# Kernel optimization log

Measured on AMD Instinct MI355X. Metric: run time of the kernel, lower is better.

The kernel has to match this reference:

```python
"""Hybrid YOCO-style decoder trunk (causal).

Layers 0..DEPTH//2-1: pre-RMSNorm RetNet retention (multi-scale per-head decay,
chunkwise-recurrent form, rotary on q/k, per-head RMS group norm, swish output gate)
+ residual, then pre-RMSNorm SwiGLU + residual.
After the last retention layer (including its SwiGLU) one shared K/V is produced from
RMSNorm(residual) and reused by every later layer.
Layers DEPTH//2..DEPTH-1: pre-RMSNorm LongNet dilated sliding-window attention with three
head groups (window, dilation) = (128,1), (512,4), (2048,16), keys gathered by stride,
T5 relative-position bias (one table shared by all attention layers), group outputs merged
per head slot weighted by their softmax denominators (exp of log-sum-exp), + residual,
then pre-RMSNorm SwiGLU + residual. Final RMSNorm.

Input x: (BATCH, SEQ, D_MODEL) float32. Output: (BATCH, SEQ, D_MODEL).
"""
import jax, jax.numpy as jnp
from jax import lax
import numpy as np

D_MODEL = 2048
BATCH = 2
SEQ = 8192
DEPTH = 4

N_RET_LAYERS = DEPTH // 2
N_ATT_LAYERS = DEPTH - N_RET_LAYERS

RET_HEADS = 8
RET_QK_DIM = D_MODEL // RET_HEADS
RET_V_DIM = 2 * RET_QK_DIM
RET_CHUNK = 128
ROPE_BASE = 10000.0

DIL_CONFIGS = ((128, 1), (512, 4), (2048, 16))
N_GROUPS = len(DIL_CONFIGS)
ATT_HEAD_DIM = 128
ATT_HEADS = D_MODEL // ATT_HEAD_DIM
REL_BUCKETS = 32
REL_MAX_DIST = 2048
FFN_DIM = -(-8 * D_MODEL // (3 * 256)) * 256
NORM_EPS = 1e-6
NEG_INF = -1e30


def _rms(x, g):
    xf = x.astype(jnp.float32)
    y = xf * lax.rsqrt(jnp.mean(xf * xf, axis=-1, keepdims=True) + NORM_EPS)
    return (y * g.astype(jnp.float32)).astype(x.dtype)


def _swiglu(h, w_in, w_out):
    z = h @ w_in
    return (jax.nn.silu(z[..., :FFN_DIM]) * z[..., FFN_DIM:]) @ w_out


def _rope(t, cos, sin):
    half = t.shape[-1] // 2
    t1, t2 = t[..., :half], t[..., half:]
    return jnp.concatenate([t1 * cos - t2 * sin, t2 * cos + t1 * sin], axis=-1)


def _retention(q, k, v):
    B_, S_, H_, dk = q.shape
    dv = v.shape[-1]
    C = RET_CHUNK
    N = S_ // C
    log_g = np.log(1.0 - 2.0 ** (-5.0 - np.arange(H_))).astype(np.float32)
    idx = np.arange(C)
    diff = idx[:, None] - idx[None, :]
    dmask = np.where(diff[None] >= 0, np.exp(log_g[:, None, None] * np.maximum(diff, 0)[None]), 0.0)
    q_dec = np.exp(log_g[None, :] * (idx[:, None] + 1))
    k_dec = np.exp(log_g[None, :] * (C - 1 - idx)[:, None])
    c_dec = np.exp(log_g * C)
    dmask = jnp.asarray(dmask, dtype=q.dtype)
    q_dec = jnp.asarray(q_dec, dtype=q.dtype)
    k_dec = jnp.asarray(k_dec, dtype=q.dtype)
    c_dec = jnp.asarray(c_dec, dtype=q.dtype)

    def chunks(t):
        return jnp.moveaxis(t.reshape(B_, N, C, H_, t.shape[-1]), 1, 0)

    def step(R, inp):
        qc, kc, vc = inp
        s = jnp.einsum('bihd,bjhd->bhij', qc, kc) * dmask
        inner = jnp.einsum('bhij,bjhe->bihe', s, vc)
        cross = jnp.einsum('bihd,bhde->bihe', qc, R) * q_dec[None, :, :, None]
        R = R * c_dec[None, :, None, None] + jnp.einsum('bjhd,bjhe->bhde', kc * k_dec[None, :, :, None], vc)
        return R, inner + cross

    R0 = jnp.zeros((B_, H_, dk, dv), q.dtype)
    _, y = lax.scan(step, R0, (chunks(q), chunks(k), chunks(v)))
    return jnp.moveaxis(y, 0, 1).reshape(B_, S_, H_, dv)


def _retention_layer(h, w_in, w_out):
    B_, S_, _ = h.shape
    nq = RET_HEADS * RET_QK_DIM
    nv = RET_HEADS * RET_V_DIM
    z = h @ w_in
    q = z[..., :nq].reshape(B_, S_, RET_HEADS, RET_QK_DIM)
    k = z[..., nq:2 * nq].reshape(B_, S_, RET_HEADS, RET_QK_DIM) * (RET_QK_DIM ** -0.5)
    v = z[..., 2 * nq:2 * nq + nv].reshape(B_, S_, RET_HEADS, RET_V_DIM)
    g = z[..., 2 * nq + nv:]
    inv = (1.0 / ROPE_BASE ** np.linspace(0.0, 1.0, RET_QK_DIM // 2)).astype(np.float32)
    ang = jnp.arange(S_, dtype=jnp.float32)[:, None] * jnp.asarray(inv)[None, :]
    cos = jnp.cos(ang)[:, None, :].astype(h.dtype)
    sin = jnp.sin(ang)[:, None, :].astype(h.dtype)
    y = _retention(_rope(q, cos, sin), _rope(k, cos, sin), v)
    yf = y.astype(jnp.float32)
    y = (yf * lax.rsqrt(jnp.mean(yf * yf, axis=-1, keepdims=True) + NORM_EPS)).astype(h.dtype)
    y = y.reshape(B_, S_, nv) * jax.nn.silu(g)
    return y @ w_out


def _t5_bucket(dist):
    n = np.maximum(dist, 0)
    max_exact = REL_BUCKETS // 2
    large = max_exact + (np.log(np.maximum(n, 1) / max_exact) / np.log(REL_MAX_DIST / max_exact)
                         * (REL_BUCKETS - max_exact)).astype(np.int32)
    large = np.minimum(large, REL_BUCKETS - 1)
    return np.where(n < max_exact, n, large).astype(np.int32)


def _to_strided(t, d, blk):
    B_, S_, H_, E_ = t.shape
    L = S_ // d
    nb = -(-L // blk)
    t = t.reshape(B_, L, d, H_, E_).transpose(0, 2, 1, 3, 4)
    t = jnp.pad(t, ((0, 0), (0, 0), (0, nb * blk - L), (0, 0), (0, 0)))
    return t.reshape(B_, d, nb, blk, H_, E_)


def _from_strided(t, S_):
    B_, d, nb, blk = t.shape[:4]
    rest = t.shape[4:]
    t = t.reshape((B_, d, nb * blk) + rest)[:, :, :S_ // d]
    t = jnp.moveaxis(t, 1, 2)
    return t.reshape((B_, S_) + rest)


def _band(t):
    prev = jnp.pad(t[:, :, :-1], ((0, 0), (0, 0), (1, 0), (0, 0), (0, 0), (0, 0)))
    return jnp.concatenate([prev, t], axis=3)


def _shared_kv(x, g_kv, w_kv, rel_bias):
    B_, S_, _ = x.shape
    kv = (_rms(x, g_kv) @ w_kv).reshape(B_, S_, 2, N_GROUPS, ATT_HEADS, ATT_HEAD_DIM)
    shared, patterns = [], []
    for gi, (window, d) in enumerate(DIL_CONFIGS):
        blk = window // d
        nb = -(-(S_ // d) // blk)
        kb = _to_strided(kv[:, :, 0, gi], d, blk)
        vb = _to_strided(kv[:, :, 1, gi], d, blk)
        i = np.arange(blk)[:, None]
        c = np.arange(2 * blk)[None, :]
        delta = blk + i - c
        band = (delta >= 0) & (delta <= blk)
        bucket = _t5_bucket(np.maximum(delta, 0) * d)
        table_g = rel_bias[:, gi * ATT_HEADS:(gi + 1) * ATT_HEADS].astype(jnp.float32)
        bias = jnp.moveaxis(table_g[bucket], -1, 0)
        mask = band[None] & ((np.arange(nb)[:, None, None] > 0) | (c >= blk)[None])
        shared.append((kb, vb))
        patterns.append((bias, jnp.asarray(mask)))
    return shared, patterns


def _dilated_group(q, kb, vb, bias, mask, d):
    S_ = q.shape[1]
    blk = kb.shape[3]
    qb = _to_strided(q, d, blk)
    kband = _band(kb)
    vband = _band(vb)
    s = jnp.einsum('brnihe,brnjhe->brnhij', qb, kband).astype(jnp.float32) * (ATT_HEAD_DIM ** -0.5) + bias
    s = jnp.where(mask[None, None, :, None], s, NEG_INF)
    m = jnp.max(s, axis=-1, keepdims=True)
    p = jnp.exp(s - m)
    den = jnp.sum(p, axis=-1, keepdims=True)
    o = jnp.einsum('brnhij,brnjhe->brnihe', (p / den).astype(vb.dtype), vband)
    lse = jnp.moveaxis((m + jnp.log(den))[..., 0], 3, 4)
    return _from_strided(o, S_), _from_strided(lse, S_)


def _dilated_layer(h, w_q, w_out, shared, patterns):
    B_, S_, _ = h.shape
    q = (h @ w_q).reshape(B_, S_, N_GROUPS, ATT_HEADS, ATT_HEAD_DIM)
    outs, lses = [], []
    for gi, (window, d) in enumerate(DIL_CONFIGS):
        kb, vb = shared[gi]
        bias, mask = patterns[gi]
        o, lse = _dilated_group(q[:, :, gi], kb, vb, bias, mask, d)
        outs.append(o)
        lses.append(lse)
    wts = jax.nn.softmax(jnp.stack(lses, axis=0), axis=0)
    o = jnp.einsum('gbsh,gbshe->bshe', wts.astype(h.dtype), jnp.stack(outs, axis=0))
    return o.reshape(B_, S_, ATT_HEADS * ATT_HEAD_DIM) @ w_out


def setup_inputs(seed: int = 0) -> dict:
    key = jax.random.key(seed)
    ks = jax.random.split(key, 13)
    res = (2.0 * DEPTH) ** -0.5
    nq = RET_HEADS * RET_QK_DIM
    nv = RET_HEADS * RET_V_DIM
    natt = N_GROUPS * ATT_HEADS * ATT_HEAD_DIM

    def nrm(k, shape, fan_in, scale=1.0):
        return jax.random.normal(k, shape, jnp.float32) * (scale * fan_in ** -0.5)

    def gain(k, shape):
        return 1.0 + 0.05 * jax.random.normal(k, shape, jnp.float32)

    return {
        "x": jax.random.normal(ks[0], (BATCH, SEQ, D_MODEL), jnp.float32),
        "g_mix": gain(ks[1], (DEPTH, D_MODEL)),
        "g_ffn": gain(ks[2], (DEPTH, D_MODEL)),
        "w_ret_in": nrm(ks[3], (N_RET_LAYERS, D_MODEL, 2 * nq + 2 * nv), D_MODEL),
        "w_ret_out": nrm(ks[4], (N_RET_LAYERS, nv, D_MODEL), nv, res),
        "g_kv": gain(ks[5], (D_MODEL,)),
        "w_kv": nrm(ks[6], (D_MODEL, 2 * natt), D_MODEL),
        "w_att_q": nrm(ks[7], (N_ATT_LAYERS, D_MODEL, natt), D_MODEL),
        "w_att_out": nrm(ks[8], (N_ATT_LAYERS, ATT_HEADS * ATT_HEAD_DIM, D_MODEL), ATT_HEADS * ATT_HEAD_DIM, res),
        "rel_bias": 0.1 * jax.random.normal(ks[9], (REL_BUCKETS, N_GROUPS * ATT_HEADS), jnp.float32),
        "w_ffn_in": nrm(ks[10], (DEPTH, D_MODEL, 2 * FFN_DIM), D_MODEL),
        "w_ffn_out": nrm(ks[11], (DEPTH, FFN_DIM, D_MODEL), FFN_DIM, res),
        "g_final": gain(ks[12], (D_MODEL,)),
    }


def reference(x, g_mix, g_ffn, w_ret_in, w_ret_out, g_kv, w_kv, w_att_q, w_att_out, rel_bias, w_ffn_in, w_ffn_out, g_final):
    shared, patterns = None, None
    for l in range(DEPTH):
        if l < N_RET_LAYERS:
            x = x + _retention_layer(_rms(x, g_mix[l]), w_ret_in[l], w_ret_out[l])
        else:
            if l == N_RET_LAYERS:
                shared, patterns = _shared_kv(x, g_kv, w_kv, rel_bias)
            j = l - N_RET_LAYERS
            x = x + _dilated_layer(_rms(x, g_mix[l]), w_att_q[j], w_att_out[j], shared, patterns)
        x = x + _swiglu(_rms(x, g_ffn[l]), w_ffn_in[l], w_ffn_out[l])
    return _rms(x, g_final)
```

## Files before the change

### kernel.hip

```cpp
#include <hip/hip_runtime.h>
#include <cstdio>
#include <cstdint>
#include <cmath>

#ifndef MK_N_LAUNCHES
#define MK_N_LAUNCHES 1
#endif


#ifndef REP_P0
#define REP_P0 1
#endif
#ifndef REP_RS
#define REP_RS 1
#endif
#ifndef REP_RO
#define REP_RO 1
#endif
#ifndef REP_AT
#define REP_AT 1
#endif
#ifndef REP_MG
#define REP_MG 1
#endif
// ... 276 lines not shown
                    if (xb) { u32x4 hw; hw.x = pk2bf(x0[0], x0[1]); hw.y = pk2bf(x0[2], x0[3]); hw.z = pk2bf(x1[0], x1[1]); hw.w = pk2bf(x1[2], x1[3]); *(u32x4*)(xb + off + bj * HALF) = hw; }
                    sq += (x0[0] * x0[0] + x0[1] * x0[1]) + (x0[2] * x0[2] + x0[3] * x0[3]) + (x1[0] * x1[0] + x1[1] * x1[1]) + (x1[2] * x1[2] + x1[3] * x1[3]); }
                sq += __shfl_xor(sq, 16); sq += __shfl_xor(sq, 32);
                sqv[ai][m] = sq; }
#pragma unroll
        for (int ai = 0; ai < 2; ++ai) { const float v = (fq == 0) ? sqv[ai][0] : (fq == 1) ? sqv[ai][1] : (fq == 2) ? sqv[ai][2] : sqv[ai][3];
            __hip_atomic_fetch_add(ssn + (row0 + ai * HALF + 16 * fq), v, __ATOMIC_RELAXED, __HIP_MEMORY_SCOPE_AGENT); }
    }
};
}

constexpr size_t MiB = 1u << 20;
constexpr size_t WS_CTL = 0, CTL_ZERO_BYTES = 2 * MiB;
constexpr int CW_TMO = 0, CW_BAR = 4096;
constexpr size_t CTL_SS = 65536;
constexpr size_t WS_COS = 2 * MiB, WS_SIN = 6 * MiB, WS_BIAS = 10 * MiB, WS_LSE = 11 * MiB;
constexpr size_t WS_W_RETIN = 16 * MiB, WS_W_RETOUT = 112 * MiB, WS_W_KV = 144 * MiB, WS_W_Q = 192 * MiB, WS_W_ATTOUT = 240 * MiB, WS_W_FFNIN = 256 * MiB, WS_W_FFNOUT = 432 * MiB;
constexpr size_t WS_X16 = 520 * MiB;
constexpr size_t WS_Z16 = 584 * MiB, WS_STATE = 968 * MiB, WS_Y = 1224 * MiB, WS_HID_RET = 584 * MiB;
constexpr size_t WS_KV = 584 * MiB, WS_QATT = 968 * MiB, WS_OG = 1160 * MiB, WS_O16 = 1160 * MiB, WS_HID_ATT = 1160 * MiB;
constexpr size_t WS_XB16 = 1032 * MiB;
constexpr size_t WS_END = 1352 * MiB;
constexpr int BIAS_PITCH = 132;

constexpr int RING_BYTES = 131072, LDS_BYTES = 147456, LDSCTL_OFF = LDS_BYTES - 512, MISC_OFF = LDSCTL_OFF + 320, NWAVES = 8;

#define RLX_AGENT __ATOMIC_RELAXED, __HIP_MEMORY_SCOPE_AGENT
#define LDS_WAIT() asm volatile("s_waitcnt lgkmcnt(0)" ::: "memory")
#define VM_WAIT() asm volatile("s_waitcnt vmcnt(0)" ::: "memory")

#define XB_TMO      128
#define XB_XCNT(j)  (256  + 64 * (j))
#define XB_XSUB(j)  (1280 + 64 * (j))
#define XB_XGEN(j)  (2304 + 64 * (j))
#define XB_TOP      3328
#define XB_TOPGEN   3392
#define XCD_BAR_WORDS 3456
#define XB_SPIN_CAP (1u << 18)
__device__ __forceinline__ unsigned xb_ld(unsigned* p)              { return __hip_atomic_load(p, __ATOMIC_RELAXED, __HIP_MEMORY_SCOPE_AGENT); }
__device__ __forceinline__ unsigned xb_add(unsigned* p, unsigned v) { return __hip_atomic_fetch_add(p, v, __ATOMIC_RELAXED, __HIP_MEMORY_SCOPE_AGENT); }
__device__ __forceinline__ unsigned xb_xcc_id() { return (unsigned)__builtin_amdgcn_s_getreg((3 << 11) | 20) & 0xFu; }
#define XB_SPIN(cond, bar) do { unsigned _sp = 0; while (cond) { __builtin_amdgcn_s_sleep(1); \
    if ((++_sp & 255u) == 0u) { if (xb_ld(&(bar)[XB_TMO])) break; if (_sp > XB_SPIN_CAP) { atomicAdd(&(bar)[XB_TMO], 1u); break; } } } } while (0)
struct XcdBarrier { unsigned* bar; unsigned x; volatile LAS unsigned* st; };
__device__ __forceinline__ XcdBarrier xcd_barrier_post(unsigned* bar, volatile LAS unsigned* st) {
    XcdBarrier b; b.bar = bar; b.x = xb_xcc_id(); b.st = st;
    if (threadIdx.x == 0) (void)xb_add(&bar[XB_XCNT(b.x)], 1u);
    return b;
}
__device__ __forceinline__ void xcd_barrier_complete(unsigned* bar, unsigned x, unsigned& nloc, unsigned& nx) {
    const unsigned G = gridDim.x * gridDim.y * gridDim.z;
    unsigned sum, cnt, mine, sp = 0u;
    for (;;) {
        sum = 0u; cnt = 0u; mine = 0u;
#pragma unroll
        for (unsigned j = 0; j < 16; ++j) { const unsigned c = xb_ld(&bar[XB_XCNT(j)]); sum += c; cnt += (c > 0u) ? 1u : 0u; mine = (j == x) ? c : mine; }
        if (sum == G) break;
        __builtin_amdgcn_s_sleep(1);
        if ((++sp & 255u) == 0u) { if (xb_ld(&bar[XB_TMO])) break; if (sp > XB_SPIN_CAP) { atomicAdd(&bar[XB_TMO], 1u); break; } }
    }
    nloc = mine > 0u ? mine : 1u; nx = cnt > 0u ? cnt : 1u;
}
__device__ __forceinline__ void xcd_barrier(const XcdBarrier& b) {
    asm volatile("s_waitcnt vmcnt(0)" ::: "memory");
    __syncthreads();
    if (threadIdx.x == 0) {
        unsigned* bar = b.bar;
        __builtin_amdgcn_s_waitcnt(0);
        unsigned nloc = b.st[0], nx = b.st[1];
        if (nloc == 0u) { xcd_barrier_complete(bar, b.x, nloc, nx); b.st[0] = nloc; b.st[1] = nx; }
        const unsigned old = xb_add(&bar[XB_XSUB(b.x)], 1u);
        const unsigned gen = old / nloc;
        if (old + 1u == (gen + 1u) * nloc) {
            __builtin_amdgcn_fence(__ATOMIC_RELEASE, "agent");
            asm volatile("s_waitcnt vmcnt(0)" ::: "memory");
            const unsigned og = xb_add(&bar[XB_TOP], 1u);
            const unsigned tg = og / nx;
            if (og + 1u == (tg + 1u) * nx) xb_add(&bar[XB_TOPGEN], 1u);
            else XB_SPIN(xb_ld(&bar[XB_TOPGEN]) == tg, bar);
            __builtin_amdgcn_fence(__ATOMIC_ACQUIRE, "agent");
            xb_add(&bar[XB_XGEN(b.x)], 1u);
            asm volatile("s_waitcnt vmcnt(0)" ::: "memory");
        } else {
            XB_SPIN(xb_ld(&bar[XB_XGEN(b.x)]) == gen, bar);
            __builtin_amdgcn_fence(__ATOMIC_ACQUIRE, "agent");
            asm volatile("s_waitcnt vmcnt(0)" ::: "memory");
        }
    }
    __syncthreads();
}

__device__ __forceinline__ float wave_sum(float v) {
#pragma unroll
    for (int o = 1; o < 64; o <<= 1) v += __shfl_xor(v, o);
    return v;
}
constexpr int TP = 272, TILE_B = 128 * TP;
__device__ __forceinline__ void tile_load(u32x4 (&r)[4], const f16* src, unsigned stride_bytes, int tid) {
    const unsigned vo = (unsigned)(tid >> 4) * stride_bytes + (unsigned)(tid & 15) * 16u;
#pragma unroll
    for (int i = 0; i < 4; ++i) r[i] = *(const u32x4*)(((const char*)src + (size_t)i * 32u * stride_bytes) + vo);
}
template <int P = TP>
__device__ __forceinline__ void tile_store(LAS unsigned char* buf, const u32x4 (&r)[4], int tid) {
    LAS unsigned char* p = buf + (tid >> 4) * P + (tid & 15) * 16;
#pragma unroll
    for (int i = 0; i < 4; ++i) *(LAS u32x4*)(p + i * 32 * P) = r[i];
}
__device__ __forceinline__ f16x8 frag_row(const LAS unsigned char* buf, int rb, int ks, int li, int g) { return *(const LAS f16x8*)(buf + (li * TP + g * 16) + (rb * 16 * TP + ks * 64)); }
template <bool PERMK, int P = TP>
__device__ __forceinline__ f16x8 frag_tr(const LAS unsigned char* buf, int kbase, int cb, int li, int g) {
    const int q = li >> 2, p = li & 3;
    const LAS unsigned char* a0 = buf + ((PERMK ? (4 * g + q) : (8 * g + q)) * P + 8 * p) + (kbase * P + 32 * cb);
    const v4i16 lo = __builtin_amdgcn_ds_read_tr16_b64_v4i16((LAS v4i16*)a0);
    const v4i16 hi = __builtin_amdgcn_ds_read_tr16_b64_v4i16((LAS v4i16*)(a0 + (PERMK ? 16 : 4) * P));
    const f16x4 l = __builtin_bit_cast(f16x4, lo), h = __builtin_bit_cast(f16x4, hi);
    return (f16x8){l[0], l[1], l[2], l[3], h[0], h[1], h[2], h[3]};
}
#ifndef STAG_SLEEP
#define STAG_SLEEP 1
#endif
#define STAGGER(w) do { if (STAG_SLEEP > 0 && (w) >= 4) __builtin_amdgcn_s_sleep(STAG_SLEEP); } while (0)
#define LBAR() do { asm volatile("s_waitcnt lgkmcnt(0)" ::: "memory"); __builtin_amdgcn_s_barrier(); asm volatile("" ::: "memory"); } while (0)
__device__ __forceinline__ u32x4 widen2(u32x2 A, u32x2 B) {
    const auto rx = __builtin_amdgcn_permlane16_swap(A.x, B.x, false, false), ry = __builtin_amdgcn_permlane16_swap(A.y, B.y, false, false);
    return (u32x4){rx[0], ry[0], rx[1], ry[1]};
}
__device__ __forceinline__ void unwiden2(u32x4 W, u32x2& A, u32x2& B) {
    const auto rx = __builtin_amdgcn_permlane16_swap(W.x, W.z, false, false), ry = __builtin_amdgcn_permlane16_swap(W.y, W.w, false, false);
    A.x = rx[0]; B.x = rx[1]; A.y = ry[0]; B.y = ry[1];
}
#define MFMA16(a, b, c) __builtin_amdgcn_mfma_f32_16x16x32_f16((a), (b), (c), 0, 0, 0)

constexpr int CONV_TOTAL = 64512, CONV_P0_END = 8192, CONV_RS0_END = 36352;
struct ConvSrc { const float *g_mix, *g_ffn, *w_ret_in, *w_ret_out, *g_kv, *w_kv, *w_att_q, *w_att_out, *w_ffn_in, *w_ffn_out; unsigned char* ws; };
struct CvItem { const float* W; const float* gain; f16* WT; int K, N, mode, bf, k0, n0; };
__device__ __forceinline__ CvItem cv_decode(const ConvSrc& c, int item) {
    CvItem t; int r, l; t.bf = 0;
    if (item < 33280) { l = item / 16640; r = item - l * 16640;
        if (r < 6144)       { t.W = c.w_ret_in + (size_t)l * DM * NRETIN; t.K = DM; t.N = NRETIN; t.gain = c.g_mix + l * DM; t.WT = (f16*)(c.ws + WS_W_RETIN) + (size_t)l * NRETIN * DM; t.mode = 0; }
        else if (r < 8192)  { r -= 6144; t.W = c.w_ret_out + (size_t)l * 4096 * DM; t.K = 4096; t.N = DM; t.gain = nullptr; t.WT = (f16*)(c.ws + WS_W_RETOUT) + (size_t)l * DM * 4096; t.mode = 0; t.bf = 1; }
        else if (r < 13824) { r -= 8192; t.W = c.w_ffn_in + (size_t)l * DM * 2 * FF; t.K = DM; t.N = 2 * FF; t.gain = c.g_ffn + l * DM; t.WT = (f16*)(c.ws + WS_W_FFNIN) + (size_t)l * 2 * FF * DM; t.mode = 1; t.bf = 1; }
        else                { r -= 13824; t.W = c.w_ffn_out + (size_t)l * FF * DM; t.K = FF; t.N = DM; t.gain = nullptr; t.WT = (f16*)(c.ws + WS_W_FFNOUT) + (size_t)l * DM * FF; t.mode = 0; t.bf = 1; }
    } else if (item < 39424) { r = item - 33280; t.W = c.w_kv; t.K = DM; t.N = NKV; t.gain = c.g_kv; t.WT = (f16*)(c.ws + WS_W_KV); t.mode = 0;
    } else { const int i3 = item - 39424; const int j = i3 / 12544; r = i3 - j * 12544; l = 2 + j;
        if (r < 3072)      { t.W = c.w_att_q + (size_t)j * DM * NATT; t.K = DM; t.N = NATT; t.gain = c.g_mix + l * DM; t.WT = (f16*)(c.ws + WS_W_Q) + (size_t)j * NATT * DM; t.mode = 0; }
        else if (r < 4096) { r -= 3072; t.W = c.w_att_out + (size_t)j * DM * DM; t.K = DM; t.N = DM; t.gain = nullptr; t.WT = (f16*)(c.ws + WS_W_ATTOUT) + (size_t)j * DM * DM; t.mode = 0; t.bf = 1; }
        else if (r < 9728) { r -= 4096; t.W = c.w_ffn_in + (size_t)l * DM * 2 * FF; t.K = DM; t.N = 2 * FF; t.gain = c.g_ffn + l * DM; t.WT = (f16*)(c.ws + WS_W_FFNIN) + (size_t)l * 2 * FF * DM; t.mode = 1; t.bf = 1; }
        else               { r -= 9728; t.W = c.w_ffn_out + (size_t)l * FF * DM; t.K = FF; t.N = DM; t.gain = nullptr; t.WT = (f16*)(c.ws + WS_W_FFNOUT) + (size_t)l * DM * FF; t.mode = 0; t.bf = 1; }
    }
    const int nnb = t.N / 64, kb = r / nnb; t.k0 = kb * 64; t.n0 = (r - kb * nnb) * 64;
    return t;
}
__device__ __forceinline__ void cv_load(const CvItem& t, float (&v)[64], int lane) {
    const float* p = t.W + (size_t)t.k0 * t.N + t.n0 + lane;
#pragma unroll
    for (int kk = 0; kk < 64; ++kk) v[kk] = p[(size_t)kk * t.N];
}
__device__ __forceinline__ void cv_store(const CvItem& t, float (&v)[64], LAS unsigned* scr, int lane) {
    if (t.gain) {
#pragma unroll
        for (int kk = 0; kk < 64; ++kk) v[kk] *= t.gain[t.k0 + kk]; }
    if (t.bf) {
#pragma unroll
        for (int p = 0; p < 32; ++p) scr[lane * 33 + p] = pk2bf(v[2 * p], v[2 * p + 1]);
    } else {
#pragma unroll
        for (int p = 0; p < 32; ++p) scr[lane * 33 + p] = pk2h(v[2 * p], v[2 * p + 1]); }
    LDS_WAIT(); asm volatile("" ::: "memory");
    const int c = lane & 7;
#pragma unroll
    for (int j = 0; j < 8; ++j) { const int n = (lane >> 3) + 8 * j; const LAS unsigned* sp = scr + n * 33 + 4 * c;
        u32x4 o; o.x = sp[0]; o.y = sp[1]; o.z = sp[2]; o.w = sp[3];
        const int ns = t.n0 + n; int row = ns;
        if (t.mode == 1) { row = (ns < FF) ? (256 * (ns >> 7) + (ns & 127)) : (256 * ((ns - FF) >> 7) + 128 + ((ns - FF) & 127)); }
        *(u32x4*)(t.WT + (size_t)row * t.K + t.k0 + 8 * c) = o; }
    LDS_WAIT(); asm volatile("" ::: "memory");
}
__device__ __forceinline__ void conv_all(const ConvSrc c, int lo, int hi, int gw, int NGW, LAS unsigned* scr, int lane) {
    int it = lo + gw;
    if (it >= hi) return;
    float va[64], vb[64];
    CvItem ca = cv_decode(c, it), cb = ca;
    cv_load(ca, va, lane);
    for (;;) {
        const bool hb = (it + NGW) < hi;
        if (hb) { cb = cv_decode(c, it + NGW); cv_load(cb, vb, lane); }
        cv_store(ca, va, scr, lane);
        if (!hb) break;
        it += NGW;
        const bool ha = (it + NGW) < hi;
        if (ha) { ca = cv_decode(c, it + NGW); cv_load(ca, va, lane); }
        cv_store(cb, vb, scr, lane);
        if (!ha) break;
        it += NGW;
    }
}
__device__ __forceinline__ void sincos_d(double a, double& s, double& c) {
    const double k = __builtin_rint(a * 0.63661977236758134308);
    double r = __builtin_fma(-k, 1.57079632679489655800e+00, a); r = __builtin_fma(-k, 6.12323399573676603587e-17, r);
    const double r2 = r * r;
    double ps = -1.0 / 121645100408832000.0;
    ps = ps * r2 + 1.0 / 355687428096000.0;  ps = ps * r2 - 1.0 / 1307674368000.0; ps = ps * r2 + 1.0 / 6227020800.0; ps = ps * r2 - 1.0 / 39916800.0;
    ps = ps * r2 + 1.0 / 362880.0; ps = ps * r2 - 1.0 / 5040.0; ps = ps * r2 + 1.0 / 120.0; ps = ps * r2 - 1.0 / 6.0; ps = ps * r2 + 1.0;
    const double sn = ps * r;
    double pc = 1.0 / 6402373705728000.0;
    pc = pc * r2 - 1.0 / 20922789888000.0; pc = pc * r2 + 1.0 / 87178291200.0; pc = pc * r2 - 1.0 / 479001600.0; pc = pc * r2 + 1.0 / 3628800.0;
    pc = pc * r2 - 1.0 / 40320.0; pc = pc * r2 + 1.0 / 720.0; pc = pc * r2 - 1.0 / 24.0; pc = pc * r2 + 0.5; const double cs = 1.0 - pc * r2;
    const int q = ((int)k) & 3;
    s = (q == 0) ? sn : (q == 1) ? cs : (q == 2) ? -sn : -cs;
    c = (q == 0) ? cs : (q == 1) ? -sn : (q == 2) ? -cs : sn;
}

template <int NET>
__device__ __forceinline__ void ret_state_phase(LAS unsigned char* lds, const f16* __restrict__ Z, f16* __restrict__ ST, int unit0, int ustride) {
    constexpr int NS = 32 / NET, VP = 32 * NET + 32, NVR = NET / 2, KP = 288, KTB = 128 * KP;
    const int tid = opaque_tid();
    const int lane = tid & 63, w = __builtin_amdgcn_readfirstlane(tid >> 6), li = lane & 15, g = lane >> 4, q = li >> 2, p = li & 3;
    LAS unsigned char* kimg = lds; LAS unsigned char* vimg = lds + 2 * KTB;
    for (int u = unit0; u < BATCH * RH * NS; u += ustride) {
        const int b = u / (RH * NS), h = (u / NS) % RH, es = u % NS;
        const float l2g = log2f(1.0f - exp2f(-5.0f - (float)h)), cdec = exp2f(128.0f * l2g);
        const f16* zb = Z + (size_t)b * SEQ * NRETIN;
        const f16* ksrc = zb + 2048 + h * 256; const f16* vsrc = zb + 4096 + h * 512 + es * (16 * NET);
        f16* stb = ST + (size_t)((b * RH + h) * NCH) * (RDV * RDK) + (size_t)(es * 16 * NET) * RDK;
        const float vscale = exp2f((float)(127 - (tid >> 2)) * l2g);
        const unsigned vo = (unsigned)((tid >> 2) * NRETIN + (tid & 3) * 8 * NVR) * 2u;
        f32x4 R[2][NET];
#pragma unroll
        for (int a = 0; a < 2; ++a)
#pragma unroll
            for (int c2 = 0; c2 < NET; ++c2) R[a][c2] = (f32x4){0.f, 0.f, 0.f, 0.f};
        u32x4 kr[3][2][4], vr[3][NVR];
#define RS_LOAD(set, c) do { const f16* kc = ksrc + (size_t)(c) * RC * NRETIN; tile_load(kr[set][0], kc, NRETIN * 2, tid); tile_load(kr[set][1], kc + 128, NRETIN * 2, tid); \
            _Pragma("unroll") for (int i = 0; i < NVR; ++i) vr[set][i] = *(const u32x4*)((const char*)(vsrc + (size_t)(c) * RC * NRETIN) + vo + 16u * i); } while (0)
#define RS_STEP(set, c) do { \
            LBAR(); \
            tile_store<KP>(kimg, kr[set][0], tid); tile_store<KP>(kimg + KTB, kr[set][1], tid); \
            _Pragma("unroll") for (int i = 0; i < NVR; ++i) { const f16x8 vv = __builtin_bit_cast(f16x8, vr[set][i]); f16x8 o; \
              _Pragma("unroll") for (int j = 0; j < 8; ++j) o[j] = (f16)((float)vv[j] * vscale); \
              *(LAS f16x8*)(vimg + (tid >> 2) * VP + (tid & 3) * 16 * NVR + 16 * i) = o; } \
            LBAR(); STAGGER(w); \
            RS_LOAD(set, ((c) + 3 < NCH) ? (c) + 3 : NCH - 1);        \
            { f16* sp = stb + (size_t)(c) * (RDV * RDK);                  \
                _Pragma("unroll") for (int et = 0; et < NET; ++et) { u32x2 o0, o1; o0.x = pk2h(R[0][et][0], R[0][et][1]); o0.y = pk2h(R[0][et][2], R[0][et][3]); o1.x = pk2h(R[1][et][0], R[1][et][1]); o1.y = pk2h(R[1][et][2], R[1][et][3]); \
                    *(u32x4*)(sp + (size_t)(16 * et + li) * RDK + 32 * w + 16 * (g & 1) + 8 * (g >> 1)) = widen2(o0, o1); } } \
            _Pragma("unroll") for (int dt = 0; dt < 2; ++dt) _Pragma("unroll") for (int et = 0; et < NET; ++et) R[dt][et] = R[dt][et] * cdec; \
            const LAS unsigned char* kt = kimg + (w >> 2) * KTB; \
            _Pragma("unroll") for (int ks = 0; ks < 4; ++ks) { \
                f16x8 bf[NET]; \
                _Pragma("unroll") for (int et = 0; et < NET; ++et) { \
                    const LAS unsigned char* a0 = vimg + (32 * ks + 4 * g + q) * VP + 32 * et + 8 * p; \
                    const v4i16 lo = __builtin_amdgcn_ds_read_tr16_b64_v4i16((LAS v4i16*)a0), hi = __builtin_amdgcn_ds_read_tr16_b64_v4i16((LAS v4i16*)(a0 + 16 * VP)); \
                    const f16x4 l = __builtin_bit_cast(f16x4, lo), hh = __builtin_bit_cast(f16x4, hi); \
                    bf[et] = (f16x8){l[0], l[1], l[2], l[3], hh[0], hh[1], hh[2], hh[3]}; } \
                _Pragma("unroll") for (int dt = 0; dt < 2; ++dt) { const f16x8 af = frag_tr<true, KP>(kt, 32 * ks, 2 * (w & 3) + dt, li, g); \
                    _Pragma("unroll") for (int et = 0; et < NET; ++et) R[dt][et] = MFMA16(af, bf[et], R[dt][et]); } } \
        } while (0)
        RS_LOAD(0, 0); RS_LOAD(1, 1); RS_LOAD(2, 2);
        RS_STEP(0, 0); RS_STEP(1, 1); RS_STEP(2, 2); RS_STEP(0, 3);
        for (int c = 4; c < NCH; c += 3) { RS_STEP(1, c); RS_STEP(2, c + 1); RS_STEP(0, c + 2); }
#undef RS_LOAD
#undef RS_STEP
        LBAR();
    }
}

struct RoUnit { const f16* zc; const f16* stc; const f16* ksrc; const f16* vsrc; int h; bool hasr; size_t tok0; };
__device__ __forceinline__ RoUnit ro_decode(int u, const f16* Z, const f16* ST) {
    RoUnit r; const int b = u >> 9, h = (u >> 6) & 7, c = u & 63;
    r.h = h; r.hasr = c > 0; r.tok0 = (size_t)b * SEQ + (size_t)c * RC; r.zc = Z + r.tok0 * NRETIN;
    r.stc = ST + (size_t)((b * RH + h) * NCH + c) * (RDV * RDK); r.ksrc = r.zc + 2048 + h * 256; r.vsrc = r.zc + 4096 + h * 512;
    return r;
}
__device__ __forceinline__ void ret_out_phase(LAS unsigned char* lds, const f16* __restrict__ Z, const f16* __restrict__ ST, f16* __restrict__ Y, int G, int bid) {
    constexpr int NU = BATCH * RH * NCH;
    if (bid >= NU) return;
    RoUnit cur = ro_decode(bid, Z, ST);
    f16x8 Qf[8];
    u32x4 pre[2][4];
    int tid = opaque_tid(), lane = tid & 63, li = lane & 15, g = lane >> 4;
    const int w = __builtin_amdgcn_readfirstlane(tid >> 6);
    unsigned qo = (unsigned)((16 * w + li) * NRETIN + 8 * g) * 2u;
#define RO_LOADQ(un) do { const char* qb_ = (const char*)((un).zc + (un).h * 256); _Pragma("unroll") for (int ks = 0; ks < 8; ++ks) Qf[ks] = *(const f16x8*)(qb_ + (qo + 64u * ks)); } while (0)
#define RO_LDK(set, un, kd)      tile_load(pre[set], (un).ksrc + (kd) * 128, NRETIN * 2, tid)
#define RO_LDR(set, un, eb, kd)  tile_load(pre[set], (un).stc + (size_t)((eb) * 128) * RDK + (kd) * 128, RDK * 2, tid)
#define RO_LDV(set, un, eb)      tile_load(pre[set], (un).vsrc + (eb) * 128, NRETIN * 2, tid)
    RO_LOADQ(cur); RO_LDK(0, cur, 0); RO_LDK(1, cur, 1);
    for (int u = bid; u < NU; u += G) {
        const bool has_next = (u + G) < NU;
        const RoUnit nxt = ro_decode(has_next ? u + G : u, Z, ST);
        const bool hasr = cur.hasr;
        tid = opaque_tid(); lane = tid & 63; li = lane & 15; g = lane >> 4;
        qo = (unsigned)((16 * w + li) * NRETIN + 8 * g) * 2u;
        LAS unsigned char* parkL = lds + 2 * TILE_B + w * 8192 + lane * 8;
        const float l2g = log2f(1.0f - exp2f(-5.0f - (float)cur.h));
        f16x8 Sf[4];
        {
            f32x4 St[8];
#pragma unroll
            for (int jt = 0; jt < 8; ++jt) St[jt] = (f32x4){0.f, 0.f, 0.f, 0.f};
#pragma unroll
            for (int kd = 0; kd < 2; ++kd) {
                LAS unsigned char* buf = lds + kd * TILE_B;
                tile_store(buf, pre[kd], tid); LBAR(); STAGGER(w);
                if (hasr) RO_LDR(kd, cur, kd, 0); else RO_LDV(kd, cur, kd);
#pragma unroll
                for (int jt = 0; jt < 8; ++jt) if (jt <= w)
#pragma unroll
                    for (int ks = 0; ks < 4; ++ks) { St[jt] = MFMA16(frag_row(buf, jt, ks, li, g), Qf[4 * kd + ks], St[jt]); if (ks == 3) __builtin_amdgcn_sched_barrier(0); }
            }
            const int tq = opaque_tid(), i = 16 * w + (tq & 15), gq = (tq >> 4) & 3;
#pragma unroll
            for (int jt = 0; jt < 8; ++jt)
#pragma unroll
                for (int r = 0; r < 4; ++r) { const int j = 16 * jt + 4 * gq + r; St[jt][r] = (i >= j) ? St[jt][r] * __builtin_amdgcn_exp2f((float)(i - j) * l2g) : 0.f; }
#pragma unroll
            for (int s = 0; s < 4; ++s) Sf[s] = (f16x8){(f16)St[2 * s][0], (f16)St[2 * s][1], (f16)St[2 * s][2], (f16)St[2 * s][3], (f16)St[2 * s + 1][0], (f16)St[2 * s + 1][1], (f16)St[2 * s + 1][2], (f16)St[2 * s + 1][3]};
        }
        const float qd = __builtin_amdgcn_exp2f((float)(16 * w + li + 1) * l2g);
        float sq = 0.f;
        f32x4 acc[16];
#pragma unroll
        for (int hf = 0; hf < 2; ++hf) {
#pragma unroll
            for (int a = 0; a < 16; ++a) acc[a] = (f32x4){0.f, 0.f, 0.f, 0.f};
            if (hasr) {
#pragma unroll
                for (int rr = 0; rr < 4; ++rr) {
                    LAS unsigned char* buf = lds + (rr & 1) * TILE_B;
                    tile_store(buf, pre[rr & 1], tid); LBAR(); STAGGER(w);
                    if (rr < 2) RO_LDR(rr & 1, cur, 2 * hf + (rr & 1), 1); else RO_LDV(rr & 1, cur, 2 * hf + (rr & 1));
                    const int ebl = rr & 1, kd = rr >> 1;
#pragma unroll
                    for (int et = 0; et < 8; ++et)
#pragma unroll
                        for (int ks = 0; ks < 4; ++ks) { acc[8 * ebl + et] = MFMA16(frag_row(buf, et, ks, li, g), Qf[4 * kd + ks], acc[8 * ebl + et]); if (ks == 3) __builtin_amdgcn_sched_barrier(0); }
                }
#pragma unroll
                for (int a = 0; a < 16; ++a) acc[a] = acc[a] * qd;
            }
#pragma unroll
            for (int ebl = 0; ebl < 2; ++ebl) {
                LAS unsigned char* buf = lds + ebl * TILE_B;
                tile_store(buf, pre[ebl], tid); LBAR(); STAGGER(w);
                if (hf == 0) { if (hasr) RO_LDR(ebl, cur, 2 + ebl, 0); else RO_LDV(ebl, cur, 2 + ebl); }
                else if (has_next) RO_LDK(ebl, nxt, ebl);
#pragma unroll
                for (int et = 0; et < 8; ++et)
#pragma unroll
                    for (int s = 0; s < 4; ++s) { if (2 * s <= w) acc[8 * ebl + et] = MFMA16(frag_tr<true>(buf, 32 * s, et, li, g), Sf[s], acc[8 * ebl + et]); if (s == 3) __builtin_amdgcn_sched_barrier(0); }
            }
#pragma unroll
            for (int a = 0; a < 16; ++a) sq += (acc[a][0] * acc[a][0] + acc[a][1] * acc[a][1]) + (acc[a][2] * acc[a][2] + acc[a][3] * acc[a][3]);
            if (hf == 0) {
#pragma unroll
                for (int a = 0; a < 16; ++a) { u32x2 o; o.x = pk2h(acc[a][0], acc[a][1]); o.y = pk2h(acc[a][2], acc[a][3]); *(LAS u32x2*)(parkL + 512 * a) = o; }
            }
        }
        sq += __shfl_xor(sq, 16); sq += __shfl_xor(sq, 32);
        const float rs = __builtin_amdgcn_rsqf(sq * (1.0f / RDV) + NORM_EPS);
        const int t2 = opaque_tid(), li2 = t2 & 15, g2 = (t2 >> 4) & 3;
        const unsigned cw = 16 * (g2 & 1) + 8 * (g2 >> 1);
        const unsigned go = (unsigned)((16 * w + li2) * NRETIN) + cw, yo = (unsigned)((16 * w + li2) * 4096) + cw;
        const f16* gp = (cur.zc + 8192 + cur.h * 512) + go; f16* yp = (Y + cur.tok0 * 4096 + cur.h * 512) + yo;
        u32x4 gw[8];
#pragma unroll
        for (int a = 0; a < 8; ++a) gw[a] = *(const u32x4*)(gp + 32 * a);
#pragma unroll
        for (int a = 0; a < 8; ++a) { u32x2 g0, g1; unwiden2(gw[a], g0, g1); const f16x4 ga = __builtin_bit_cast(f16x4, g0), gb = __builtin_bit_cast(f16x4, g1);
            const f16x4 pa = __builtin_bit_cast(f16x4, *(const LAS u32x2*)(parkL + 512 * (2 * a))), pb = __builtin_bit_cast(f16x4, *(const LAS u32x2*)(parkL + 512 * (2 * a + 1)));
            u32x2 o0, o1; o0.x = pk2bf((float)pa[0] * rs * (float)ga[0], (float)pa[1] * rs * (float)ga[1]); o0.y = pk2bf((float)pa[2] * rs * (float)ga[2], (float)pa[3] * rs * (float)ga[3]);
            o1.x = pk2bf((float)pb[0] * rs * (float)gb[0], (float)pb[1] * rs * (float)gb[1]); o1.y = pk2bf((float)pb[2] * rs * (float)gb[2], (float)pb[3] * rs * (float)gb[3]);
            *(u32x4*)(yp + 32 * a) = widen2(o0, o1); }
#pragma unroll
        for (int a = 0; a < 8; ++a) gw[a] = *(const u32x4*)(gp + 256 + 32 * a);
#pragma unroll
        for (int a = 0; a < 8; ++a) { u32x2 g0, g1; unwiden2(gw[a], g0, g1); const f16x4 ga = __builtin_bit_cast(f16x4, g0), gb = __builtin_bit_cast(f16x4, g1);
            const f32x4 av = acc[2 * a], bv = acc[2 * a + 1];
            u32x2 o0, o1; o0.x = pk2bf(av[0] * rs * (float)ga[0], av[1] * rs * (float)ga[1]); o0.y = pk2bf(av[2] * rs * (float)ga[2], av[3] * rs * (float)ga[3]);
            o1.x = pk2bf(bv[0] * rs * (float)gb[0], bv[1] * rs * (float)gb[1]); o1.y = pk2bf(bv[2] * rs * (float)gb[2], bv[3] * rs * (float)gb[3]);
            *(u32x4*)(yp + 256 + 32 * a) = widen2(o0, o1); }
        __builtin_amdgcn_sched_barrier(0);
        if (has_next) RO_LOADQ(nxt);
        cur = nxt;
    }
#undef RO_LOADQ
#undef RO_LDK
#undef RO_LDR
#undef RO_LDV
    LBAR();
}

constexpr int BIAS_ROW = 160, BIAS_PAD = 16;
struct AttUnit { const f16* k0; const f16* k1; const f16* q; unsigned kstride; int gi, hs, d, lse0; bool hasp, cont; size_t tok0; };
__device__ __forceinline__ AttUnit att_decode(int k, int bid, int G, const f16* KV, const f16* QA) {
    AttUnit a; const int u = (bid + (k >> 2) * G) * 4 + (k & 3);
    const int gi = u >> 11, rem = u & 2047, b = rem >> 10, hs = (rem >> 6) & 15, rb = rem & 63, dsh = 2 * gi, d = 1 << dsh, nb = rb & ((64 >> dsh) - 1), r = rb >> (6 - dsh);
    a.gi = gi; a.hs = hs; a.d = d; a.hasp = nb > 0; a.cont = (k & 3) != 0; a.tok0 = (size_t)b * SEQ + r + (size_t)(nb * 128) * d;
    a.lse0 = ((gi * 16 + hs) * BATCH + b) * SEQ + r * (SEQ >> dsh) + nb * 128;
    a.k1 = KV + a.tok0 * NKV + gi * 2048 + hs * 128; a.k0 = a.k1 - (size_t)128 * d * NKV; a.kstride = (unsigned)d * NKV * 2u;
    a.q = QA + a.tok0 * NATT + gi * 2048 + hs * 128;
    return a;
}
__device__ __forceinline__ void att_phase(const bool MERGE, LAS unsigned char* lds, const f16* __restrict__ KV, const f16* __restrict__ QA, f16* OG, float* LSE,
                                          const float* __restrict__ biasT, int G, int bid0, int run0, int nrun, f16* __restrict__ O16) {
    const int bid = run0 + bid0;
    const int tid = opaque_tid();
    const int lane = tid & 63, w = __builtin_amdgcn_readfirstlane(tid >> 6), li = lane & 15, g = lane >> 4;
    LAS float* biasL = (LAS float*)(lds + 4 * TILE_B);
    const int nk = (bid0 < nrun) ? 4 * ((nrun - 1 - bid0) / G + 1) : 0;
    if (nk == 0) return;
    AttUnit cur = att_decode(0, bid, G, KV, QA);
    u32x4 A[4], B[4]; f16x8 Qn[4]; float bn = 0.f;
// ... 329 lines not shown
```

Baseline: 8.801 ms.

## Vectorize weight conversion without LDS transpose; shrink retention-state prefetch depth

The weight conversion pass now loads float4 vectors per lane, each lane covering a 16x4 sub-block, and packs and stores the transposed f16/bf16 rows straight from registers. This removes the LDS scratch round trip and its waits, and replaces scalar strided loads with wider ones. Separately, the retention state phase prefetches chunks two ahead instead of three, using two register buffer sets. That cuts register pressure and may raise occupancy, at the cost of less latency hiding.

```diff
diff --git a/kernel.hip b/kernel.hip
--- a/kernel.hip
+++ b/kernel.hip
@@ -452,35 +452,32 @@
     const int nnb = t.N / 64, kb = r / nnb; t.k0 = kb * 64; t.n0 = (r - kb * nnb) * 64;
     return t;
 }
-__device__ __forceinline__ void cv_load(const CvItem& t, float (&v)[64], int lane) {
-    const float* p = t.W + (size_t)t.k0 * t.N + t.n0 + lane;
-#pragma unroll
-    for (int kk = 0; kk < 64; ++kk) v[kk] = p[(size_t)kk * t.N];
-}
-__device__ __forceinline__ void cv_store(const CvItem& t, float (&v)[64], LAS unsigned* scr, int lane) {
-    if (t.gain) {
-#pragma unroll
-        for (int kk = 0; kk < 64; ++kk) v[kk] *= t.gain[t.k0 + kk]; }
-    if (t.bf) {
-#pragma unroll
-        for (int p = 0; p < 32; ++p) scr[lane * 33 + p] = pk2bf(v[2 * p], v[2 * p + 1]);
-    } else {
-#pragma unroll
-        for (int p = 0; p < 32; ++p) scr[lane * 33 + p] = pk2h(v[2 * p], v[2 * p + 1]); }
-    LDS_WAIT(); asm volatile("" ::: "memory");
-    const int c = lane & 7;
-#pragma unroll
-    for (int j = 0; j < 8; ++j) { const int n = (lane >> 3) + 8 * j; const LAS unsigned* sp = scr + n * 33 + 4 * c;
-        u32x4 o; o.x = sp[0]; o.y = sp[1]; o.z = sp[2]; o.w = sp[3];
-        const int ns = t.n0 + n; int row = ns;
+__device__ __forceinline__ void cv_load(const CvItem& t, f32x4 (&x)[16], int lane) {
+    const float* p = t.W + (size_t)(t.k0 + 16 * (lane >> 4)) * t.N + t.n0 + 4 * (lane & 15);
+#pragma unroll
+    for (int i = 0; i < 16; ++i) x[i] = *(const f32x4*)(p + (size_t)i * t.N);
+}
+__device__ __forceinline__ void cv_store(const CvItem& t, f32x4 (&x)[16], LAS unsigned* scr, int lane) {
+    const int kq = lane >> 4, nq = lane & 15;
+    if (t.gain) { const f32x4* gp = (const f32x4*)(t.gain + t.k0 + 16 * kq);
+#pragma unroll
+        for (int m = 0; m < 4; ++m) { const f32x4 gq = gp[m]; x[4 * m] = x[4 * m] * gq[0]; x[4 * m + 1] = x[4 * m + 1] * gq[1]; x[4 * m + 2] = x[4 * m + 2] * gq[2]; x[4 * m + 3] = x[4 * m + 3] * gq[3]; } }
+#pragma unroll
+    for (int j = 0; j < 4; ++j) {
+        const int ns = t.n0 + 4 * nq + j; int row = ns;
         if (t.mode == 1) { row = (ns < FF) ? (256 * (ns >> 7) + (ns & 127)) : (256 * ((ns - FF) >> 7) + 128 + ((ns - FF) & 127)); }
-        *(u32x4*)(t.WT + (size_t)row * t.K + t.k0 + 8 * c) = o; }
-    LDS_WAIT(); asm volatile("" ::: "memory");
+        u32x4 lo, hi;
+        if (t.bf) { lo = (u32x4){pk2bf(x[0][j], x[1][j]), pk2bf(x[2][j], x[3][j]), pk2bf(x[4][j], x[5][j]), pk2bf(x[6][j], x[7][j])};
+                    hi = (u32x4){pk2bf(x[8][j], x[9][j]), pk2bf(x[10][j], x[11][j]), pk2bf(x[12][j], x[13][j]), pk2bf(x[14][j], x[15][j])}; }
+        else      { lo = (u32x4){pk2h(x[0][j], x[1][j]), pk2h(x[2][j], x[3][j]), pk2h(x[4][j], x[5][j]), pk2h(x[6][j], x[7][j])};
+                    hi = (u32x4){pk2h(x[8][j], x[9][j]), pk2h(x[10][j], x[11][j]), pk2h(x[12][j], x[13][j]), pk2h(x[14][j], x[15][j])}; }
+        f16* dst = t.WT + (size_t)row * t.K + t.k0 + 16 * kq;
+        *(u32x4*)(dst) = lo; *(u32x4*)(dst + 8) = hi; }
 }
 __device__ __forceinline__ void conv_all(const ConvSrc c, int lo, int hi, int gw, int NGW, LAS unsigned* scr, int lane) {
     int it = lo + gw;
     if (it >= hi) return;
-    float va[64], vb[64];
+    f32x4 va[16], vb[16];
     CvItem ca = cv_decode(c, it), cb = ca;
     cv_load(ca, va, lane);
     for (;;) {
@@ -531,7 +528,7 @@
         for (int a = 0; a < 2; ++a)
 #pragma unroll
             for (int c2 = 0; c2 < NET; ++c2) R[a][c2] = (f32x4){0.f, 0.f, 0.f, 0.f};
-        u32x4 kr[3][2][4], vr[3][NVR];
+        u32x4 kr[2][2][4], vr[2][NVR];
 #define RS_LOAD(set, c) do { const f16* kc = ksrc + (size_t)(c) * RC * NRETIN; tile_load(kr[set][0], kc, NRETIN * 2, tid); tile_load(kr[set][1], kc + 128, NRETIN * 2, tid); \
             _Pragma("unroll") for (int i = 0; i < NVR; ++i) vr[set][i] = *(const u32x4*)((const char*)(vsrc + (size_t)(c) * RC * NRETIN) + vo + 16u * i); } while (0)
 #define RS_STEP(set, c) do { \
@@ -541,7 +538,7 @@
               _Pragma("unroll") for (int j = 0; j < 8; ++j) o[j] = (f16)((float)vv[j] * vscale); \
               *(LAS f16x8*)(vimg + (tid >> 2) * VP + (tid & 3) * 16 * NVR + 16 * i) = o; } \
             LBAR(); STAGGER(w); \
-            RS_LOAD(set, ((c) + 3 < NCH) ? (c) + 3 : NCH - 1);        \
+            RS_LOAD(set, ((c) + 2 < NCH) ? (c) + 2 : NCH - 1);        \
             { f16* sp = stb + (size_t)(c) * (RDV * RDK);                  \
                 _Pragma("unroll") for (int et = 0; et < NET; ++et) { u32x2 o0, o1; o0.x = pk2h(R[0][et][0], R[0][et][1]); o0.y = pk2h(R[0][et][2], R[0][et][3]); o1.x = pk2h(R[1][et][0], R[1][et][1]); o1.y = pk2h(R[1][et][2], R[1][et][3]); \
                     *(u32x4*)(sp + (size_t)(16 * et + li) * RDK + 32 * w + 16 * (g & 1) + 8 * (g >> 1)) = widen2(o0, o1); } } \
@@ -557,9 +554,9 @@
                 _Pragma("unroll") for (int dt = 0; dt < 2; ++dt) { const f16x8 af = frag_tr<true, KP>(kt, 32 * ks, 2 * (w & 3) + dt, li, g); \
                     _Pragma("unroll") for (int et = 0; et < NET; ++et) R[dt][et] = MFMA16(af, bf[et], R[dt][et]); } } \
         } while (0)
-        RS_LOAD(0, 0); RS_LOAD(1, 1); RS_LOAD(2, 2);
-        RS_STEP(0, 0); RS_STEP(1, 1); RS_STEP(2, 2); RS_STEP(0, 3);
-        for (int c = 4; c < NCH; c += 3) { RS_STEP(1, c); RS_STEP(2, c + 1); RS_STEP(0, c + 2); }
+        RS_LOAD(0, 0); RS_LOAD(1, 1);
+        RS_STEP(0, 0); RS_STEP(1, 1);
+        for (int c = 2; c < NCH; c += 2) { RS_STEP(0, c); RS_STEP(1, c + 1); }
 #undef RS_LOAD
 #undef RS_STEP
         LBAR();
```

Result: no change. 8.785 ms (-0.2%).
